# Kernel optimization log

Measured on AMD Instinct MI355X. Metric: run time of the kernel, lower is better.

## Reference

```python
"""One layer of a chunk-causal hybrid streaming-encoder trunk.

Inputs:  x (BATCH, SEQ, D_MODEL) float32 residual stream,
         c (BATCH, D_MODEL) float32 per-sequence conditioning vector,
         plus per-layer parameters stacked on a leading DEPTH axis.
Output:  (BATCH, SEQ, D_MODEL).

Layer = macaron half-step SwiGLU FFN -> parallel token mixer -> macaron half-step SwiGLU FFN.
Every sub-layer uses sandwich RMSNorm (pre + post) and adaLN shift/scale/gate from c.
Token mixer: one combined input projection feeding (A) a short gated depthwise conv
branch (LFM2 style) and (B) an HGRN2 gated linear recurrence with state expansion,
merged by per-channel sigmoid gates (Griffin style), then one output projection.
"""
import jax, jax.numpy as jnp
from jax import lax
import numpy as np

D_MODEL = 1024
BATCH = 8
SEQ = 8192
DEPTH = 1

CHUNK = 64
EPS = 1e-6
ADA_SLOTS = 9
N_NORMS = 6
D_FF = 2816
FFN_RES_W = 0.5
CONV_WIDTH = D_MODEL
CONV_K = 3
HG_HEADS = 8
HG_DK = D_MODEL // HG_HEADS
HG_DV = D_MODEL // HG_HEADS
HG_WIDTH = HG_HEADS * HG_DK
MIX_WIDTHS = (CONV_WIDTH, CONV_WIDTH, CONV_WIDTH,
              HG_WIDTH, HG_WIDTH, HG_WIDTH, HG_WIDTH,
              D_MODEL, D_MODEL)
MIX_IN = sum(MIX_WIDTHS)
MIX_SPLITS = tuple(int(v) for v in np.cumsum(MIX_WIDTHS)[:-1])


def _rmsnorm(x, g):
    xf = x.astype(jnp.float32)
    xf = xf * lax.rsqrt(jnp.mean(xf * xf, axis=-1, keepdims=True) + EPS)
    return (xf * g.astype(jnp.float32)).astype(x.dtype)


def _modulate(h, shift, scale):
    return h * (1.0 + scale[:, None, :]) + shift[:, None, :]


def _swiglu(h, w_in, w_out):
    a, b = jnp.split(h @ w_in, 2, axis=-1)
    return (jax.nn.silu(a) * b) @ w_out


def _short_conv(u, w, b):
    s = u.shape[1]
    up = jnp.pad(u, ((0, 0), (CONV_K - 1, 0), (0, 0)))
    y = b[None, None, :]
    for j in range(CONV_K):
        y = y + w[j][None, None, :] * up[:, j:j + s, :]
    return y


def _to_chunks(t):
    b, s, h, d = t.shape
    return t.reshape(b, s // CHUNK, CHUNK, h, d).transpose(1, 0, 3, 2, 4)


def _hgrn2_chunkwise(q, k, v, log_f):
    """S_t = diag(f_t) S_{t-1} + k_t v_t^T,  o_t = S_t^T q_t  (k_t = 1 - f_t).
    q, k, log_f: (B, S, H, DK); v: (B, S, H, DV). Returns (B, S, H, DV) float32."""
    bsz, s, h, _ = q.shape
    qc, kc, vc = _to_chunks(q), _to_chunks(k), _to_chunks(v)
    ac = jnp.cumsum(_to_chunks(log_f), axis=3)
    causal = jnp.tril(jnp.ones((CHUNK, CHUNK), dtype=bool))[:, :, None]

    def step(state, inp):
        q_i, k_i, v_i, a_i = inp
        o_inter = jnp.einsum('bhtk,bhkv->bhtv', q_i * jnp.exp(a_i), state)
        diff = a_i[:, :, :, None, :] - a_i[:, :, None, :, :]
        decay = jnp.exp(jnp.where(causal, diff, -jnp.inf))
        scores = jnp.einsum('bhtk,bhtsk,bhsk->bhts', q_i, decay, k_i)
        o_intra = jnp.einsum('bhts,bhsv->bhtv', scores, v_i)
        a_last = a_i[:, :, -1:, :]
        k_dec = k_i * jnp.exp(a_last - a_i)
        state = (jnp.exp(a_last[:, :, 0, :])[..., None] * state
                 + jnp.einsum('bhsk,bhsv->bhkv', k_dec, v_i))
        return state, o_inter + o_intra

    s0 = jnp.zeros((bsz, h, HG_DK, HG_DV), jnp.float32)
    _, oc = lax.scan(step, s0, (qc, kc, vc, ac))
    return oc.transpose(1, 0, 3, 2, 4).reshape(bsz, s, h, HG_DV)


def _mixer(h, w_mix_in, conv_w, conv_b, w_conv_out, hg_norm_g, lb, w_hg_out, w_mix_out):
    bsz, s, _ = h.shape
    u = h @ w_mix_in
    cb, cc, cv, hq, hf, hi, hg, ga, gb = jnp.split(u, MIX_SPLITS, axis=-1)

    ya = (cb * _short_conv(cc * cv, conv_w, conv_b)) @ w_conv_out

    hf32 = hf.astype(jnp.float32)
    lb32 = lb.astype(jnp.float32)
    log_f = jnp.logaddexp(jnp.log(lb32), jnp.log1p(-lb32) + jax.nn.log_sigmoid(hf32))
    k = -jnp.expm1(log_f)
    q = jax.nn.silu(hq.astype(jnp.float32))
    shp = (bsz, s, HG_HEADS, HG_DK)
    o = _hgrn2_chunkwise(q.reshape(shp), k.reshape(shp),
                         hi.astype(jnp.float32).reshape(bsz, s, HG_HEADS, HG_DV),
                         log_f.reshape(shp))
    o = _rmsnorm(o, hg_norm_g.reshape(HG_HEADS, HG_DV)).reshape(bsz, s, HG_WIDTH)
    o = (o * jax.nn.silu(hg.astype(jnp.float32))).astype(h.dtype)
    yb = o @ w_hg_out

    m = jax.nn.sigmoid(ga) * ya + jax.nn.sigmoid(gb) * yb
    return m @ w_mix_out


def setup_inputs(seed: int = 0) -> dict:
    key = jax.random.key(seed)
    ks = jax.random.split(key, 17)
    L, D = DEPTH, D_MODEL

    def nrm(k, shape, scale):
        return jax.random.normal(k, shape, jnp.float32) * scale

    return {
        "x": nrm(ks[0], (BATCH, SEQ, D), 1.0),
        "c": nrm(ks[1], (BATCH, D), 1.0),
        "w_ada": nrm(ks[2], (L, D, ADA_SLOTS * D), D ** -0.5),
        "b_ada": nrm(ks[3], (L, ADA_SLOTS * D), 0.02),
        "norm_gains": 1.0 + nrm(ks[4], (L, N_NORMS, D), 0.05),
        "w_ffn1_in": nrm(ks[5], (L, D, 2 * D_FF), D ** -0.5),
        "w_ffn1_out": nrm(ks[6], (L, D_FF, D), D_FF ** -0.5),
        "w_mix_in": nrm(ks[7], (L, D, MIX_IN), D ** -0.5),
        "conv_w": nrm(ks[8], (L, CONV_K, CONV_WIDTH), CONV_K ** -0.5),
        "conv_b": nrm(ks[9], (L, CONV_WIDTH), 0.02),
        "w_conv_out": nrm(ks[10], (L, CONV_WIDTH, D), CONV_WIDTH ** -0.5),
        "hg_norm_g": 1.0 + nrm(ks[11], (L, HG_WIDTH), 0.05),
        "lb_logits": nrm(ks[12], (L + 1, HG_WIDTH), 1.0),
        "w_hg_out": nrm(ks[13], (L, HG_WIDTH, D), HG_WIDTH ** -0.5),
        "w_mix_out": nrm(ks[14], (L, D, D), D ** -0.5),
        "w_ffn2_in": nrm(ks[15], (L, D, 2 * D_FF), D ** -0.5),
        "w_ffn2_out": nrm(ks[16], (L, D_FF, D), D_FF ** -0.5),
    }


def reference(x, c, w_ada, b_ada, norm_gains, w_ffn1_in, w_ffn1_out, w_mix_in, conv_w,
              conv_b, w_conv_out, hg_norm_g, lb_logits, w_hg_out, w_mix_out,
              w_ffn2_in, w_ffn2_out):
    lb_all = jnp.cumsum(jax.nn.softmax(lb_logits.astype(jnp.float32), axis=0), axis=0)
    lb_all = lb_all.astype(x.dtype)
    c_act = jax.nn.silu(c)
    for l in range(DEPTH):
        ada = c_act @ w_ada[l] + b_ada[l]
        sh1, sc1, g1, sh2, sc2, g2, sh3, sc3, g3 = jnp.split(ada, ADA_SLOTS, axis=-1)
        ng = norm_gains[l]

        h = _modulate(_rmsnorm(x, ng[0]), sh1, sc1)
        y = _rmsnorm(_swiglu(h, w_ffn1_in[l], w_ffn1_out[l]), ng[1])
        x = x + FFN_RES_W * g1[:, None, :] * y

        h = _modulate(_rmsnorm(x, ng[2]), sh2, sc2)
        y = _mixer(h, w_mix_in[l], conv_w[l], conv_b[l], w_conv_out[l], hg_norm_g[l],
                   lb_all[l], w_hg_out[l], w_mix_out[l])
        y = _rmsnorm(y, ng[3])
        x = x + g2[:, None, :] * y

        h = _modulate(_rmsnorm(x, ng[4]), sh3, sc3)
        y = _rmsnorm(_swiglu(h, w_ffn2_in[l], w_ffn2_out[l]), ng[5])
        x = x + FFN_RES_W * g3[:, None, :] * y
    return x
```

## Files before the change

kernel.hip:

```cpp
#include <hip/hip_runtime.h>
#include <hip/hip_cooperative_groups.h>
#include <cstdio>
#include <cstdint>
namespace cg = cooperative_groups;

#define LAS __attribute__((address_space(3)))
#define GAS __attribute__((address_space(1)))
template <class T> __device__ __forceinline__ T* as_global(T* p) { unsigned long long u = (unsigned long long)p; asm volatile("" : "+s"(u)); return (T*)(GAS T*)u; }
typedef unsigned short bf16_t;
typedef short bf16x8 __attribute__((ext_vector_type(8)));
typedef short s16x4 __attribute__((ext_vector_type(4)));
typedef float f32x4 __attribute__((ext_vector_type(4)));
typedef float f32x2 __attribute__((ext_vector_type(2)));
typedef unsigned u32x4 __attribute__((ext_vector_type(4)));
typedef unsigned u32x2 __attribute__((ext_vector_type(2)));

constexpr int D = 1024, NB = 8, SEQ = 8192, M = NB * SEQ, FF = 2816, NMIX = 9216;
constexpr int NG = 2, SG = SEQ / NG, MG = NB * SG, CH = 64, NCH = SG / CH;
constexpr float EPS = 1e-6f;
constexpr int NTHREADS = 512, NWAVES = 8;

constexpr size_t MiB = 1u << 20;
constexpr size_t WS_ADA = 0;
constexpr size_t WS_LB = 320 * 1024;
constexpr size_t WS_HALO = 384 * 1024;
constexpr size_t WS_PLOC = 512 * 1024;
constexpr size_t WS_SBUF = 1 * MiB;
constexpr size_t WS_CTL = 5 * MiB, CTL_BYTES = 65536;
constexpr size_t WS_W1IN = 6 * MiB, WS_W1OUT = 17 * MiB, WS_WMIX = 23 * MiB, WS_WCO = 41 * MiB, WS_WHO = 43 * MiB, WS_WMO = 45 * MiB, WS_W2IN = 47 * MiB, WS_W2OUT = 58 * MiB;
constexpr size_t WS_H1 = 64 * MiB, WS_ACT1 = 192 * MiB, WS_Y1 = 544 * MiB;
constexpr size_t WS_H2 = 64 * MiB;
constexpr size_t WS_CB = 192 * MiB, WS_P = 256 * MiB, WS_Q = 320 * MiB, WS_LF = 384 * MiB, WS_V = 448 * MiB, WS_GS = 512 * MiB, WS_SA = 576 * MiB, WS_SB = 640 * MiB, WS_O = 704 * MiB, WS_KK = 832 * MiB;
constexpr size_t WS_XB = 896 * MiB;
constexpr size_t WS_H3 = 192 * MiB, WS_ACT2 = 320 * MiB, WS_Y2 = 672 * MiB;
constexpr size_t WS_END = 1024 * MiB;

constexpr int LDS_BYTES = 158 * 1024;
constexpr int MISC_OFF = LDS_BYTES - 64;

__device__ __forceinline__ float bf2f(unsigned b) { return __uint_as_float(b << 16); }
__device__ __forceinline__ float bflo(unsigned w) { return __uint_as_float(w << 16); }
__device__ __forceinline__ float bfhi(unsigned w) { return __uint_as_float(w & 0xffff0000u); }
typedef __bf16 bf16v2 __attribute__((ext_vector_type(2)));
__device__ __forceinline__ unsigned cvt_pk_bf16(float lo, float hi) { const f32x2 v = {lo, hi}; const bf16v2 r = __builtin_convertvector(v, bf16v2); return __builtin_bit_cast(unsigned, r); }
__device__ __forceinline__ float fsigmoid(float x) { return __builtin_amdgcn_rcpf(1.0f + __expf(-x)); }
__device__ __forceinline__ float fsilu(float x) { return x * fsigmoid(x); }
__device__ __forceinline__ float wave_sum(float v) {
#pragma unroll
    for (int o = 1; o < 64; o <<= 1) v += __shfl_xor(v, o);
    return v;
}

namespace pg8 {
constexpr int BM = 256, BK = 64, HALF = 128, HTB = HALF * BK * 2, STAGE_BYTES = 8 * HTB, NXCD = 8, WGM = 16;
__host__ __device__ __forceinline__ int lds_byte(int r, int c) { const int st = (r >> 4) * 2 + (c >> 5), rr = r & 15, cc = c & 31, ob = rr * 64 + cc * 2; return st * 1024 + (ob ^ (((ob >> 9) & 1) << 5)); }
__host__ __device__ __forceinline__ void stage_rc(int b, int& R, int& C) { const int st = b / 1024, sb = b % 1024, swz = sb ^ (((sb >> 9) & 1) << 5); R = (st >> 1) * 16 + swz / 64; C = (st & 1) * 32 + (swz % 64) / 2; }
__host__ __device__ __forceinline__ int perm32(int rho) { const int n = rho >> 4, i = rho & 15; return 8 * (i >> 2) + 4 * n + (i & 3); }

struct Unit { int pm, pn; };
struct Gemm { const bf16_t* A; const bf16_t* Bt; int M, N, K; };

struct StaticOrder {
    int nM, nN, nwg, G, c;
    __host__ __device__ void init(int M_, int N_, int G_, int c_) { nM = M_ / BM; nN = N_ / BM; nwg = nM * nN; G = G_; c = c_; }
    __host__ __device__ bool next(int i, Unit& u) const {
        const long L = (long)i * G + c; if (L >= nwg) return false;
        int wgid = (int)L; { const int q = nwg / NXCD, r = nwg % NXCD, xcd = wgid % NXCD, off = wgid / NXCD; wgid = (xcd < r ? xcd * (q + 1) : r * (q + 1) + (xcd - r) * q) + off; }
        const int nig = WGM * nN, gid = wgid / nig, fm = gid * WGM, gsz = (nM - fm) < WGM ? (nM - fm) : WGM;
        u.pm = fm + ((wgid % nig) % gsz); u.pn = (wgid % nig) / gsz; return true;
    }
};

template <class Epi>
__device__ __forceinline__ void gemm_phase(LAS unsigned char* lds, const Gemm g, const StaticOrder& S, const Epi& E, const int tid) {
    const int wid = __builtin_amdgcn_readfirstlane(tid >> 6), lane = tid & 63, wr = wid >> 2, wc = wid & 3, fr = lane & 15, fq = lane >> 4;
    const int K = g.K, nt = K / BK;
    unsigned voffA[2], voffB[2];
#pragma unroll
    for (int i = 0; i < 2; ++i) { int R, C; stage_rc(tid * 16 + i * 8192, R, C); const int Rb = ((R & ~31) + perm32(R & 31));
        voffA[i] = (unsigned)(R * K + C) * 2u; voffB[i] = (unsigned)(Rb * K + C) * 2u; }
    const size_t kstep = (size_t)(BK * 2);
    const size_t hstep = (size_t)HALF * K * 2;
    const size_t tstep = 2 * hstep;
    const unsigned ldsw = (unsigned)wid * 1024u;
    const int aoff = lds_byte(wr * 64 + fr, fq * 8), boff = lds_byte(wc * 32 + fr, fq * 8);
#define PG8_SA(b, h) (((b) * 2 + (h)) * HTB)
#define PG8_SB(b, h) ((4 + (b) * 2 + (h)) * HTB)
#define PG8_STAGE(bufoff, gbase, voff) do { _Pragma("unroll") for (int _i = 0; _i < 2; ++_i) \
        __builtin_amdgcn_global_load_lds((const unsigned*)((const char*)(gbase) + (voff)[_i]), (LAS unsigned*)(lds + (bufoff) + ldsw + _i * 8192), 16, 0, 0); } while (0)
#define PG8_LDA(dst, b, h) do { _Pragma("unroll") for (int m = 0; m < 4; ++m) _Pragma("unroll") for (int k = 0; k < 2; ++k) dst[m][k] = *(const LAS bf16x8*)(lds + PG8_SA(b, h) + aoff + m * 2048 + k * 1024); } while (0)
#define PG8_LDB(dst, b, h) do { _Pragma("unroll") for (int n = 0; n < 2; ++n) _Pragma("unroll") for (int k = 0; k < 2; ++k) dst[n][k] = *(const LAS bf16x8*)(lds + PG8_SB(b, h) + boff + n * 2048 + k * 1024); } while (0)
#define PG8_MMA(ai, bj, At, Bt) do { __builtin_amdgcn_s_setprio(1); _Pragma("unroll") for (int m = 0; m < 4; ++m) _Pragma("unroll") for (int n = 0; n < 2; ++n) _Pragma("unroll") for (int k = 0; k < 2; ++k) \
        acc[ai][bj][m][n] = __builtin_amdgcn_mfma_f32_16x16x32_bf16(Bt[n][k], At[m][k], acc[ai][bj][m][n], 0, 0, 0); __builtin_amdgcn_s_setprio(0); } while (0)
#define PG8_WAIT_V(n) asm volatile("s_waitcnt vmcnt(" #n ")" ::: "memory")
#define PG8_WAIT_L(n) asm volatile("s_waitcnt lgkmcnt(" #n ")" ::: "memory")
#define PG8_BAR __builtin_amdgcn_s_barrier()
#define PG8_SCHED __builtin_amdgcn_sched_barrier(0)
    Unit cur, nxt; int ui = 0;
    if (!S.next(0, cur)) return;
    f32x4 acc[2][2][4][2];
#pragma unroll
    for (int a = 0; a < 2; ++a)
#pragma unroll
        for (int b = 0; b < 2; ++b)
#pragma unroll
            for (int m = 0; m < 4; ++m)
#pragma unroll
                for (int n = 0; n < 2; ++n) acc[a][b][m][n] = (f32x4){0.f, 0.f, 0.f, 0.f};
    bf16x8 At[4][2], B0[2][2], B1[2][2];
    const char* cA = (const char*)g.A + (size_t)cur.pm * tstep; const char* cB = (const char*)g.Bt + (size_t)cur.pn * tstep;
    PG8_STAGE(PG8_SB(0, 0), cB, voffB); PG8_STAGE(PG8_SB(0, 1), cB + hstep, voffB); PG8_STAGE(PG8_SA(0, 0), cA, voffA); PG8_STAGE(PG8_SA(0, 1), cA + hstep, voffA);
    if (wr == 1) PG8_BAR;
    PG8_WAIT_V(2); PG8_BAR;
    PG8_STAGE(PG8_SB(1, 0), cB + kstep, voffB); PG8_STAGE(PG8_SA(1, 0), cA + kstep, voffA); PG8_STAGE(PG8_SB(1, 1), cB + hstep + kstep, voffB);
    PG8_WAIT_V(6); PG8_BAR;
    for (;;) {
        const bool has_next = S.next(ui + 1, nxt);
        const char* nA = has_next ? (const char*)g.A + (size_t)nxt.pm * tstep : cA; const char* nB = has_next ? (const char*)g.Bt + (size_t)nxt.pn * tstep : cB;
        for (int t = 0; t < nt; t += 2) {
            const bool last = (t == nt - 2);
            const char* a1 = cA + (size_t)(t + 1) * kstep;
            const char* a2 = last ? nA : cA + (size_t)(t + 2) * kstep; const char* b2 = last ? nB : cB + (size_t)(t + 2) * kstep;
            const char* a3 = a2 + kstep; const char* b3 = b2 + kstep;
            PG8_LDB(B0, 0, 0); PG8_LDB(B1, 0, 1); PG8_SCHED; PG8_LDA(At, 0, 0); PG8_STAGE(PG8_SA(1, 1), a1 + hstep, voffA);
            PG8_WAIT_V(8); PG8_WAIT_L(0); PG8_BAR; PG8_MMA(0, 0, At, B0); PG8_MMA(0, 1, At, B1); PG8_BAR; PG8_SCHED;
            PG8_LDA(At, 0, 1); PG8_STAGE(PG8_SB(0, 0), b2, voffB); PG8_STAGE(PG8_SB(0, 1), b2 + hstep, voffB); PG8_STAGE(PG8_SA(0, 0), a2, voffA);
            PG8_WAIT_V(8); PG8_WAIT_L(0); PG8_BAR; PG8_MMA(1, 0, At, B0); PG8_MMA(1, 1, At, B1); PG8_BAR; PG8_SCHED;
            PG8_LDB(B0, 1, 0); PG8_LDB(B1, 1, 1); PG8_SCHED; PG8_LDA(At, 1, 0); PG8_STAGE(PG8_SA(0, 1), a2 + hstep, voffA);
            PG8_WAIT_V(8); PG8_WAIT_L(0); PG8_BAR; PG8_MMA(0, 0, At, B0); PG8_MMA(0, 1, At, B1); PG8_BAR; PG8_SCHED;
            PG8_LDA(At, 1, 1); PG8_STAGE(PG8_SB(1, 0), b3, voffB); PG8_STAGE(PG8_SB(1, 1), b3 + hstep, voffB); PG8_STAGE(PG8_SA(1, 0), a3, voffA);
            PG8_WAIT_V(8); PG8_WAIT_L(0); PG8_BAR; PG8_MMA(1, 0, At, B0); PG8_MMA(1, 1, At, B1); PG8_BAR; PG8_SCHED;
        }
        if (wr == 0) PG8_BAR;
        E(acc, cur, wr, wc, fr, fq);
        if (!has_next) break;
#pragma unroll
        for (int a = 0; a < 2; ++a)
#pragma unroll
            for (int b = 0; b < 2; ++b)
#pragma unroll
                for (int m = 0; m < 4; ++m)
#pragma unroll
                    for (int n = 0; n < 2; ++n) acc[a][b][m][n] = (f32x4){0.f, 0.f, 0.f, 0.f};
        cur = nxt; cA = nA; cB = nB; ++ui;
        if (wr == 1) PG8_BAR;
    }
    PG8_WAIT_V(0);
    PG8_BAR;
#undef PG8_SA
#undef PG8_SB
#undef PG8_STAGE
#undef PG8_LDA
#undef PG8_LDB
#undef PG8_MMA
#undef PG8_WAIT_V
#undef PG8_WAIT_L
#undef PG8_BAR
#undef PG8_SCHED
}

typedef f32x4 AccT[2][2][4][2];

struct EpiStore {
    bf16_t* O; int ldc;
    __device__ __forceinline__ void operator()(const AccT& acc, const Unit& u, int wr, int wc, int fr, int fq) const {
        const int row0 = u.pm * BM + wr * 64 + fr, col0 = u.pn * BM + wc * 32 + 8 * fq;
#pragma unroll
        for (int ai = 0; ai < 2; ++ai)
#pragma unroll
            for (int m = 0; m < 4; ++m) { bf16_t* rowp = O + (size_t)(row0 + ai * HALF + m * 16) * ldc + col0;
#pragma unroll
                for (int bj = 0; bj < 2; ++bj) { const f32x4 v0 = acc[ai][bj][m][0], v1 = acc[ai][bj][m][1];
                    u32x4 w; w.x = cvt_pk_bf16(v0[0], v0[1]); w.y = cvt_pk_bf16(v0[2], v0[3]); w.z = cvt_pk_bf16(v1[0], v1[1]); w.w = cvt_pk_bf16(v1[2], v1[3]);
                    __builtin_nontemporal_store(w, (u32x4*)(rowp + bj * HALF)); } }
    }
};
struct EpiSwiGLU {
    bf16_t* O; int ldc;
    __device__ __forceinline__ void operator()(const AccT& acc, const Unit& u, int wr, int wc, int fr, int fq) const {
        const int row0 = u.pm * BM + wr * 64 + fr, col0 = u.pn * HALF + wc * 32 + 8 * fq;
#pragma unroll
        for (int ai = 0; ai < 2; ++ai)
#pragma unroll
            for (int m = 0; m < 4; ++m) { bf16_t* rowp = O + (size_t)(row0 + ai * HALF + m * 16) * ldc + col0;
                float r[8];
#pragma unroll
                for (int n = 0; n < 2; ++n)
#pragma unroll
                    for (int j = 0; j < 4; ++j) { const float a = acc[ai][0][m][n][j], b = acc[ai][1][m][n][j]; r[n * 4 + j] = fsilu(a) * b; }
                u32x4 w; w.x = cvt_pk_bf16(r[0], r[1]); w.y = cvt_pk_bf16(r[2], r[3]); w.z = cvt_pk_bf16(r[4], r[5]); w.w = cvt_pk_bf16(r[6], r[7]);
                __builtin_nontemporal_store(w, (u32x4*)rowp); }
    }
};
template <int MODE> struct EpiGate {
    bf16_t* SA; const bf16_t* SB;
    __device__ __forceinline__ void operator()(const AccT& acc, const Unit& u, int wr, int wc, int fr, int fq) const {
        const int row0 = u.pm * BM + wr * 64 + fr, col0 = u.pn * BM + wc * 32 + 8 * fq;
#pragma unroll
        for (int ai = 0; ai < 2; ++ai)
#pragma unroll
            for (int m = 0; m < 4; ++m) { const size_t off = (size_t)(row0 + ai * HALF + m * 16) * D + col0;
#pragma unroll
                for (int bj = 0; bj < 2; ++bj) { const f32x4 v0 = acc[ai][bj][m][0], v1 = acc[ai][bj][m][1];
                    const u32x4 s = *(const u32x4*)(SA + off + bj * HALF);
                    float r[8];
                    if (MODE == 0) {
                        r[0] = bflo(s.x) * v0[0]; r[1] = bfhi(s.x) * v0[1]; r[2] = bflo(s.y) * v0[2]; r[3] = bfhi(s.y) * v0[3];
                        r[4] = bflo(s.z) * v1[0]; r[5] = bfhi(s.z) * v1[1]; r[6] = bflo(s.w) * v1[2]; r[7] = bfhi(s.w) * v1[3];
                    } else {
                        const u32x4 t = *(const u32x4*)(SB + off + bj * HALF);
                        r[0] = bflo(s.x) + bflo(t.x) * v0[0]; r[1] = bfhi(s.x) + bfhi(t.x) * v0[1]; r[2] = bflo(s.y) + bflo(t.y) * v0[2]; r[3] = bfhi(s.y) + bfhi(t.y) * v0[3];
                        r[4] = bflo(s.z) + bflo(t.z) * v1[0]; r[5] = bfhi(s.z) + bfhi(t.z) * v1[1]; r[6] = bflo(s.w) + bflo(t.w) * v1[2]; r[7] = bfhi(s.w) + bfhi(t.w) * v1[3];
                    }
                    u32x4 w; w.x = cvt_pk_bf16(r[0], r[1]); w.y = cvt_pk_bf16(r[2], r[3]); w.z = cvt_pk_bf16(r[4], r[5]); w.w = cvt_pk_bf16(r[6], r[7]);
                    *(u32x4*)(SA + off + bj * HALF) = w; } }
    }
};
struct EpiMix {
    bf16_t *CB, *P, *Q, *LF, *V, *GS, *SA, *SB; const float* lb; bf16_t* KK;
    template <int TYPE>
    __device__ __forceinline__ void tile(bf16_t* O, const AccT& acc, int row0, int colbase) const {
#pragma unroll
        for (int bj = 0; bj < 2; ++bj) { const int col = colbase + bj * HALF;
            float lbv[8];
            if (TYPE == 3) { const f32x4 l0 = *(const f32x4*)(lb + col), l1 = *(const f32x4*)(lb + col + 4);
#pragma unroll
                for (int j = 0; j < 4; ++j) { lbv[j] = l0[j]; lbv[4 + j] = l1[j]; } }
#pragma unroll
            for (int ai = 0; ai < 2; ++ai)
#pragma unroll
                for (int m = 0; m < 4; ++m) { float r[8];
#pragma unroll
                    for (int n = 0; n < 2; ++n)
#pragma unroll
                        for (int j = 0; j < 4; ++j) { const float x = acc[ai][bj][m][n][j]; float y;
                            if (TYPE == 0) y = x; else if (TYPE == 1) y = fsilu(x); else if (TYPE == 2) y = fsigmoid(x);
                            else { const float l = lbv[n * 4 + j], sg = fsigmoid(x); y = __logf(l + (1.0f - l) * sg); }
                            r[n * 4 + j] = y; }
                    u32x4 w; w.x = cvt_pk_bf16(r[0], r[1]); w.y = cvt_pk_bf16(r[2], r[3]); w.z = cvt_pk_bf16(r[4], r[5]); w.w = cvt_pk_bf16(r[6], r[7]);
                    __builtin_nontemporal_store(w, (u32x4*)(O + (size_t)(row0 + ai * HALF + m * 16) * D + col)); } }
    }
    __device__ __forceinline__ void operator()(const AccT& acc, const Unit& u, int wr, int wc, int fr, int fq) const {
        const int row0 = u.pm * BM + wr * 64 + fr, pn = u.pn;
        if (pn >= 4 && pn < 12) {
            const int col0 = (pn - 4) * HALF + wc * 32 + 8 * fq;
#pragma unroll
            for (int ai = 0; ai < 2; ++ai)
#pragma unroll
                for (int m = 0; m < 4; ++m) { float r[8];
#pragma unroll
                    for (int n = 0; n < 2; ++n)
#pragma unroll
                        for (int j = 0; j < 4; ++j) r[n * 4 + j] = acc[ai][0][m][n][j] * acc[ai][1][m][n][j];
                    u32x4 w; w.x = cvt_pk_bf16(r[0], r[1]); w.y = cvt_pk_bf16(r[2], r[3]); w.z = cvt_pk_bf16(r[4], r[5]); w.w = cvt_pk_bf16(r[6], r[7]);
                    __builtin_nontemporal_store(w, (u32x4*)(P + (size_t)(row0 + ai * HALF + m * 16) * D + col0)); }
            return;
        }
        const int colbase = (pn & 3) * BM + wc * 32 + 8 * fq;
        if (pn < 4) tile<0>(CB, acc, row0, colbase);
        else if (pn < 16) tile<1>(Q, acc, row0, colbase);
        else if (pn < 20) tile<3>(LF, acc, row0, colbase);
        else if (pn < 24) tile<0>(V, acc, row0, colbase);
        else if (pn < 28) tile<1>(GS, acc, row0, colbase);
        else if (pn < 32) tile<2>(SA, acc, row0, colbase);
        else tile<2>(SB, acc, row0, colbase);
    }
};
}

struct Args { const float* in[17]; float* out; unsigned char* ws; };
enum { I_X = 0, I_C, I_WADA, I_BADA, I_NG, I_W1IN, I_W1OUT, I_WMIX, I_CONVW, I_CONVB, I_WCO, I_HGG, I_LBL, I_WHO, I_WMO, I_W2IN, I_W2OUT };

struct Ctx { int tid, lane, wave, G, bid; unsigned char* ws; };
__device__ __forceinline__ Ctx mkctx(unsigned char* ws_in) {
    Ctx c; int t = threadIdx.x; asm volatile("" : "+v"(t)); c.tid = t; c.lane = t & 63; c.wave = __builtin_amdgcn_readfirstlane(t >> 6);
    int g = gridDim.x; asm volatile("" : "+s"(g)); c.G = g; int b = blockIdx.x; asm volatile("" : "+s"(b)); c.bid = b;
    unsigned char* w = ws_in; asm volatile("" : "+s"(w)); c.ws = as_global(w); return c;
}

__device__ __forceinline__ int map_row(int mode, int n0) {
    if (mode == 1) { const int half = n0 >= FF ? 1 : 0; const int j = n0 - half * FF; return (j >> 7) * 256 + half * 128 + (j & 127); }
    if (mode == 2) { const int s = n0 >> 10, j = n0 & 1023; if (s == 1 || s == 2) return (4 + (j >> 7)) * 256 + (s - 1) * 128 + (j & 127); return n0; }
    return n0;
}
__device__ __forceinline__ void p0_transpose_item(const float* W, int K, int N, bf16_t* WT, int mode, LAS float* scr, int item, int lane) {
    const int nblk = N / 32, kb = item / nblk, nb = item % nblk, k0 = 64 * kb, n0 = 32 * nb;
    const int drow = map_row(mode, n0);
    float wv[32];
#pragma unroll
    for (int i = 0; i < 32; ++i) wv[i] = W[(size_t)(k0 + 2 * i + (lane >> 5)) * N + n0 + (lane & 31)];
#pragma unroll
    for (int i = 0; i < 32; ++i) scr[(2 * i + (lane >> 5)) * 33 + (lane & 31)] = wv[i];
    asm volatile("s_waitcnt lgkmcnt(0)" ::: "memory");
    const int c = lane & 7;
#pragma unroll
    for (int j = 0; j < 4; ++j) { const int n = (lane >> 3) + 8 * j; const LAS float* s = scr + (8 * c) * 33 + n;
        u32x4 o; o.x = cvt_pk_bf16(s[0 * 33], s[1 * 33]); o.y = cvt_pk_bf16(s[2 * 33], s[3 * 33]); o.z = cvt_pk_bf16(s[4 * 33], s[5 * 33]); o.w = cvt_pk_bf16(s[6 * 33], s[7 * 33]);
        *(u32x4*)(WT + (size_t)(drow + n) * K + k0 + 8 * c) = o; }
    asm volatile("s_waitcnt lgkmcnt(0)" ::: "memory");
}

__device__ __forceinline__ void p0_prologue(const Args& a, LAS unsigned char* lds, const Ctx& cx) {
    unsigned char* ws = cx.ws;
    const int G = cx.G, tid = cx.tid, wave = cx.wave, lane = cx.lane, bid = cx.bid;
    {
        LAS float* sc = (LAS float*)lds;
        LAS float* red = (LAS float*)(lds + 32768);
        for (int i = tid; i < NB * D; i += NTHREADS) sc[i] = fsilu(a.in[I_C][i]);
        __syncthreads();
        const float* wada = a.in[I_WADA];
        float* ada = (float*)(ws + WS_ADA);
        for (int nb = bid; nb < 9 * D / 64; nb += G) {
            const int n = nb * 64 + lane, k0 = wave * 128;
            float acc[8];
#pragma unroll
            for (int b = 0; b < 8; ++b) acc[b] = 0.f;
#pragma unroll 16
            for (int kk = 0; kk < 128; ++kk) { const float wv = wada[(size_t)(k0 + kk) * (9 * D) + n];
#pragma unroll
                for (int b = 0; b < 8; ++b) acc[b] += sc[b * D + k0 + kk] * wv; }
#pragma unroll
            for (int b = 0; b < 8; ++b) red[(wave * 8 + b) * 64 + lane] = acc[b];
            __syncthreads();
            { const int b = tid >> 6; float s = 0.f;
#pragma unroll
              for (int w = 0; w < 8; ++w) s += red[(w * 8 + b) * 64 + lane];
              ada[b * (9 * D) + n] = s + a.in[I_BADA][n]; }
            __syncthreads();
        }
    }
    if (bid == G - 1) {
        float* lbo = (float*)(ws + WS_LB); const float* ll = a.in[I_LBL];
        for (int c = tid; c < D; c += NTHREADS) lbo[c] = 1.0f / (1.0f + expf(ll[D + c] - ll[c]));
    }
    __syncthreads();
    LAS float* scr = (LAS float*)(lds + 49152 + wave * 8704);
    const int gw = bid * NWAVES + wave, NGW = G * NWAVES;
    constexpr int I_FI = (D / 64) * (2 * FF / 32), I_FO = (FF / 64) * (D / 32), I_MI = (D / 64) * (NMIX / 32), I_SQ = (D / 64) * (D / 32);
    constexpr int NITEMS = 2 * I_FI + 2 * I_FO + I_MI + 3 * I_SQ;
    for (int it = gw; it < NITEMS; it += NGW) {
        int r = it;
        if (r < I_MI) { p0_transpose_item(a.in[I_WMIX], D, NMIX, (bf16_t*)(ws + WS_WMIX), 2, scr, r, lane); continue; } r -= I_MI;
        if (r < I_FI) { p0_transpose_item(a.in[I_W1IN], D, 2 * FF, (bf16_t*)(ws + WS_W1IN), 1, scr, r, lane); continue; } r -= I_FI;
        if (r < I_FI) { p0_transpose_item(a.in[I_W2IN], D, 2 * FF, (bf16_t*)(ws + WS_W2IN), 1, scr, r, lane); continue; } r -= I_FI;
        if (r < I_FO) { p0_transpose_item(a.in[I_W1OUT], FF, D, (bf16_t*)(ws + WS_W1OUT), 0, scr, r, lane); continue; } r -= I_FO;
        if (r < I_FO) { p0_transpose_item(a.in[I_W2OUT], FF, D, (bf16_t*)(ws + WS_W2OUT), 0, scr, r, lane); continue; } r -= I_FO;
        if (r < I_SQ) { p0_transpose_item(a.in[I_WCO], D, D, (bf16_t*)(ws + WS_WCO), 0, scr, r, lane); continue; } r -= I_SQ;
        if (r < I_SQ) { p0_transpose_item(a.in[I_WHO], D, D, (bf16_t*)(ws + WS_WHO), 0, scr, r, lane); continue; } r -= I_SQ;
        p0_transpose_item(a.in[I_WMO], D, D, (bf16_t*)(ws + WS_WMO), 0, scr, r, lane);
    }
}

__device__ __forceinline__ int gm_row(int m) { return ((m >> 12) & 1) * MG + (m >> 13) * SG + (m & (SG - 1)); }

__device__ __forceinline__ void normmod_phase(const float* x, const float* ng, const float* ada, int shslot, int scslot, bf16_t* H, const Ctx& cx) {
    const int wave = cx.wave, lane = cx.lane; const int gw = cx.bid * NWAVES + wave, NGW = cx.G * NWAVES;
    constexpr int RB = 4;
    for (int m4 = gw; m4 < M / RB; m4 += NGW) {
        const int m0 = m4 * RB, b = m0 >> 13;
        f32x4 v[RB][4];
#pragma unroll
        for (int r = 0; r < RB; ++r) { const f32x4* xr = (const f32x4*)(x + (size_t)(m0 + r) * D) + lane;
#pragma unroll
            for (int j = 0; j < 4; ++j) v[r][j] = xr[64 * j]; }
        float rstd[RB];
#pragma unroll
        for (int r = 0; r < RB; ++r) { float s = 0.f;
#pragma unroll
            for (int j = 0; j < 4; ++j) s += (v[r][j].x * v[r][j].x + v[r][j].y * v[r][j].y) + (v[r][j].z * v[r][j].z + v[r][j].w * v[r][j].w);
            rstd[r] = rsqrtf(wave_sum(s) * (1.f / D) + EPS); }
        const float* sh = ada + (size_t)b * 9 * D + shslot * D; const float* sc = ada + (size_t)b * 9 * D + scslot * D;
#pragma unroll
        for (int j = 0; j < 4; ++j) { const int c = 4 * lane + 256 * j;
            const f32x4 gv = *(const f32x4*)(ng + c), scv = *(const f32x4*)(sc + c), shv = *(const f32x4*)(sh + c);
            const f32x4 mul = gv * (scv + 1.0f);
#pragma unroll
            for (int r = 0; r < RB; ++r) { const f32x4 h = v[r][j] * rstd[r] * mul + shv;
                u32x2 w; w.x = cvt_pk_bf16(h.x, h.y); w.y = cvt_pk_bf16(h.z, h.w); ((u32x2*)(H + (size_t)(m0 + r) * D) + lane)[64 * j] = w; } }
    }
}

template <bool HAS_NEXT, bool Y_GM, bool H_GM, bool XIN_BF, bool XOUT_BF>
__device__ __forceinline__ void res_phase(const bf16_t* Y, const void* xin_, void* xout_, float wres, const float* ada, int gslot, const float* ng_post,
                                          const float* ng_pre, int shslot, int scslot, bf16_t* H, const Ctx& cx) {
    const int wave = cx.wave, lane = cx.lane; const int gw = cx.bid * NWAVES + wave, NGW = cx.G * NWAVES;
    constexpr int RB = XIN_BF ? 4 : 2;
    for (int m4 = gw; m4 < M / RB; m4 += NGW) {
        const int m0 = m4 * RB, b = m0 >> 13;
        const size_t y0 = Y_GM ? (size_t)gm_row(m0) : (size_t)m0;
        u32x2 yw[RB][4]; f32x4 xv[RB][4];
#pragma unroll
        for (int r = 0; r < RB; ++r) { const u32x2* yr = (const u32x2*)(Y + (y0 + r) * D) + lane;
#pragma unroll
            for (int j = 0; j < 4; ++j) { yw[r][j] = yr[64 * j];
                if (XIN_BF) { const u32x2 xw = ((const u32x2*)((const bf16_t*)xin_ + (size_t)(m0 + r) * D) + lane)[64 * j]; xv[r][j] = (f32x4){bflo(xw.x), bfhi(xw.x), bflo(xw.y), bfhi(xw.y)}; }
                else xv[r][j] = ((const f32x4*)((const float*)xin_ + (size_t)(m0 + r) * D) + lane)[64 * j]; } }
        float rstd[RB];
#pragma unroll
        for (int r = 0; r < RB; ++r) { float s = 0.f;
#pragma unroll
            for (int j = 0; j < 4; ++j) { const f32x4 y = (f32x4){bflo(yw[r][j].x), bfhi(yw[r][j].x), bflo(yw[r][j].y), bfhi(yw[r][j].y)}; s += (y.x * y.x + y.y * y.y) + (y.z * y.z + y.w * y.w); }
            rstd[r] = rsqrtf(wave_sum(s) * (1.f / D) + EPS) * wres; }
        const float* gp = ada + (size_t)b * 9 * D + gslot * D;
        float s2[RB];
#pragma unroll
        for (int r = 0; r < RB; ++r) s2[r] = 0.f;
#pragma unroll
        for (int j = 0; j < 4; ++j) { const int c = 4 * lane + 256 * j;
            const f32x4 gn = *(const f32x4*)(gp + c) * *(const f32x4*)(ng_post + c);
#pragma unroll
            for (int r = 0; r < RB; ++r) { const f32x4 y = (f32x4){bflo(yw[r][j].x), bfhi(yw[r][j].x), bflo(yw[r][j].y), bfhi(yw[r][j].y)};
                const f32x4 xn = xv[r][j] + gn * (y * rstd[r]); xv[r][j] = xn;
                if (XOUT_BF) { u32x2 xw; xw.x = cvt_pk_bf16(xn.x, xn.y); xw.y = cvt_pk_bf16(xn.z, xn.w); ((u32x2*)((bf16_t*)xout_ + (size_t)(m0 + r) * D) + lane)[64 * j] = xw; }
                else ((f32x4*)((float*)xout_ + (size_t)(m0 + r) * D) + lane)[64 * j] = xn;
                s2[r] += (xn.x * xn.x + xn.y * xn.y) + (xn.z * xn.z + xn.w * xn.w); } }
        if (HAS_NEXT) {
            float rstd2[RB];
#pragma unroll
            for (int r = 0; r < RB; ++r) rstd2[r] = rsqrtf(wave_sum(s2[r]) * (1.f / D) + EPS);
            const float* sh = ada + (size_t)b * 9 * D + shslot * D; const float* sc = ada + (size_t)b * 9 * D + scslot * D;
            const size_t h0 = H_GM ? (size_t)gm_row(m0) : (size_t)m0;
#pragma unroll
            for (int j = 0; j < 4; ++j) { const int c = 4 * lane + 256 * j;
                const f32x4 gv = *(const f32x4*)(ng_pre + c), scv = *(const f32x4*)(sc + c), shv = *(const f32x4*)(sh + c);
                const f32x4 mul = gv * (scv + 1.0f);
#pragma unroll
                for (int r = 0; r < RB; ++r) { const f32x4 h = xv[r][j] * rstd2[r] * mul + shv;
                    u32x2 w; w.x = cvt_pk_bf16(h.x, h.y); w.y = cvt_pk_bf16(h.z, h.w); ((u32x2*)(H + (h0 + r) * D) + lane)[64 * j] = w; } }
        }
    }
}

__device__ __forceinline__ void conv_phase(bf16_t* CB, const bf16_t* P, bf16_t* HALO, const float* cw, const float* cbias, int g, const Ctx& cx) {
    const int wave = cx.wave, lane = cx.lane; const int gw = cx.bid * NWAVES + wave, NGW = cx.G * NWAVES;
    constexpr int RB = 4;
    for (int r4 = gw; r4 < MG / RB; r4 += NGW) {
        const int r0 = r4 * RB, b = r0 >> 12, t0 = r0 & (SG - 1);
        u32x4 cb[RB][2], p[RB + 2][2];
#pragma unroll
        for (int j = 0; j < 2; ++j) { const int c = 8 * lane + 512 * j;
#pragma unroll
            for (int r = 0; r < RB; ++r) { cb[r][j] = *(const u32x4*)(CB + (size_t)(r0 + r) * D + c); p[r + 2][j] = *(const u32x4*)(P + (size_t)(r0 + r) * D + c); }
            if (t0 >= 2) { p[0][j] = *(const u32x4*)(P + (size_t)(r0 - 2) * D + c); p[1][j] = *(const u32x4*)(P + (size_t)(r0 - 1) * D + c); }
            else if (g > 0) { p[0][j] = *(const u32x4*)(HALO + (size_t)(b * 2 + 0) * D + c); p[1][j] = *(const u32x4*)(HALO + (size_t)(b * 2 + 1) * D + c); }
            else { p[0][j] = (u32x4){0u, 0u, 0u, 0u}; p[1][j] = (u32x4){0u, 0u, 0u, 0u}; } }
        if (g == 0 && t0 == SG - RB) {
#pragma unroll
            for (int j = 0; j < 2; ++j) { const int c = 8 * lane + 512 * j;
                *(u32x4*)(HALO + (size_t)(b * 2 + 0) * D + c) = p[RB][j]; *(u32x4*)(HALO + (size_t)(b * 2 + 1) * D + c) = p[RB + 1][j]; } }
#pragma unroll
        for (int j = 0; j < 2; ++j) { const int c = 8 * lane + 512 * j;
            float w0[8], w1[8], w2[8], bs[8];
#pragma unroll
            for (int h = 0; h < 2; ++h) { const f32x4 a0 = *(const f32x4*)(cw + c + 4 * h), a1 = *(const f32x4*)(cw + D + c + 4 * h), a2 = *(const f32x4*)(cw + 2 * D + c + 4 * h), bb = *(const f32x4*)(cbias + c + 4 * h);
#pragma unroll
                for (int e = 0; e < 4; ++e) { w0[4 * h + e] = a0[e]; w1[4 * h + e] = a1[e]; w2[4 * h + e] = a2[e]; bs[4 * h + e] = bb[e]; } }
#pragma unroll
            for (int r = 0; r < RB; ++r) {
                const unsigned cbw[4] = {cb[r][j].x, cb[r][j].y, cb[r][j].z, cb[r][j].w}, p0w[4] = {p[r + 2][j].x, p[r + 2][j].y, p[r + 2][j].z, p[r + 2][j].w},
                               p1w[4] = {p[r + 1][j].x, p[r + 1][j].y, p[r + 1][j].z, p[r + 1][j].w}, p2w[4] = {p[r][j].x, p[r][j].y, p[r][j].z, p[r][j].w};
                float r8[8];
#pragma unroll
                for (int e = 0; e < 4; ++e) {
                    r8[2 * e] = bflo(cbw[e]) * (w0[2 * e] * bflo(p2w[e]) + w1[2 * e] * bflo(p1w[e]) + w2[2 * e] * bflo(p0w[e]) + bs[2 * e]);
                    r8[2 * e + 1] = bfhi(cbw[e]) * (w0[2 * e + 1] * bfhi(p2w[e]) + w1[2 * e + 1] * bfhi(p1w[e]) + w2[2 * e + 1] * bfhi(p0w[e]) + bs[2 * e + 1]);
                }
                u32x4 w; w.x = cvt_pk_bf16(r8[0], r8[1]); w.y = cvt_pk_bf16(r8[2], r8[3]); w.z = cvt_pk_bf16(r8[4], r8[5]); w.w = cvt_pk_bf16(r8[6], r8[7]);
                *(u32x4*)(CB + (size_t)(r0 + r) * D + c) = w; } }
    }
}

__device__ __forceinline__ void og_phase(const float* O, const bf16_t* GS, const float* gain, bf16_t* OG, const Ctx& cx) {
    const int wave = cx.wave, lane = cx.lane; const int gw = cx.bid * NWAVES + wave, NGW = cx.G * NWAVES;
    constexpr int RB = 4;
    const int c = 16 * lane;
    for (int r4 = gw; r4 < MG / RB; r4 += NGW) {
        const int r0 = r4 * RB;
        f32x4 o[RB][4]; u32x4 gsv[RB][2]; u32x4 ow_[RB][2];
#pragma unroll
        for (int r = 0; r < RB; ++r) { const bf16_t* op = (const bf16_t*)O + (size_t)(r0 + r) * D + c;
            ow_[r][0] = *(const u32x4*)op; ow_[r][1] = *(const u32x4*)(op + 8);
            gsv[r][0] = *(const u32x4*)(GS + (size_t)(r0 + r) * D + c); gsv[r][1] = *(const u32x4*)(GS + (size_t)(r0 + r) * D + c + 8); }
        f32x4 gn[4];
#pragma unroll
        for (int j = 0; j < 4; ++j) gn[j] = *(const f32x4*)(gain + c + 4 * j);
#pragma unroll
        for (int r = 0; r < RB; ++r) { float s = 0.f;
            { const unsigned w8[8] = {ow_[r][0].x, ow_[r][0].y, ow_[r][0].z, ow_[r][0].w, ow_[r][1].x, ow_[r][1].y, ow_[r][1].z, ow_[r][1].w};
#pragma unroll
              for (int j = 0; j < 4; ++j) o[r][j] = (f32x4){bflo(w8[2 * j]), bfhi(w8[2 * j]), bflo(w8[2 * j + 1]), bfhi(w8[2 * j + 1])}; }
#pragma unroll
            for (int j = 0; j < 4; ++j) s += (o[r][j].x * o[r][j].x + o[r][j].y * o[r][j].y) + (o[r][j].z * o[r][j].z + o[r][j].w * o[r][j].w);
            s += __shfl_xor(s, 1); s += __shfl_xor(s, 2); s += __shfl_xor(s, 4);
            const float rstd = rsqrtf(s * (1.f / 128.f) + EPS);
            const unsigned gw4[8] = {gsv[r][0].x, gsv[r][0].y, gsv[r][0].z, gsv[r][0].w, gsv[r][1].x, gsv[r][1].y, gsv[r][1].z, gsv[r][1].w};
            unsigned ow[8];
#pragma unroll
            for (int j = 0; j < 4; ++j) {
                const float a0 = o[r][j].x * rstd * gn[j].x * bflo(gw4[2 * j]), a1 = o[r][j].y * rstd * gn[j].y * bfhi(gw4[2 * j]);
                const float a2 = o[r][j].z * rstd * gn[j].z * bflo(gw4[2 * j + 1]), a3 = o[r][j].w * rstd * gn[j].w * bfhi(gw4[2 * j + 1]);
                ow[2 * j] = cvt_pk_bf16(a0, a1); ow[2 * j + 1] = cvt_pk_bf16(a2, a3); }
            *(u32x4*)(OG + (size_t)(r0 + r) * D + c) = (u32x4){ow[0], ow[1], ow[2], ow[3]};
            *(u32x4*)(OG + (size_t)(r0 + r) * D + c + 8) = (u32x4){ow[4], ow[5], ow[6], ow[7]}; }
    }
}

namespace scan {
constexpr int SQB = 272;
constexpr int SVB = 144;
constexpr int L_QD = 0, L_QT = L_QD + 64 * SQB, L_KT0 = L_QT + 64 * SQB, L_KT1 = L_KT0 + 32 * SQB, L_ST = L_KT1 + 64 * SQB, L_VT = L_ST + 2 * 32 * SQB,
              L_TQ = L_VT + 2 * 32 * SVB, L_TK = L_TQ + 64 * SQB, L_TL = L_TK + 64 * SQB, L_END = L_TL + 64 * SQB;
static_assert(L_END <= MISC_OFF, "scan LDS map");
#define LBAR() do { asm volatile("s_waitcnt lgkmcnt(0)" ::: "memory"); __builtin_amdgcn_s_barrier(); asm volatile("" ::: "memory"); } while (0)
#define MF(a, b, c) __builtin_amdgcn_mfma_f32_16x16x32_bf16((a), (b), (c), 0, 0, 0)

__device__ __forceinline__ void scan_phase(LAS unsigned char* lds, const bf16_t* Qb, const bf16_t* LFb, const bf16_t* KKb, const bf16_t* Vb, float* Ob, float* SBUF, int g, const Ctx& cx) {
    const int tid = cx.tid, w = cx.wave, lane = cx.lane;
    const int l15 = lane & 15, quad = lane >> 4;
    const f32x4 Z4 = (f32x4){0.f, 0.f, 0.f, 0.f};
    for (int unit = cx.bid; unit < 256; unit += cx.G) {
        const int xcd = unit & 7, jj0 = unit >> 3, vs = jj0 & 3, bh = xcd * 8 + (jj0 >> 2), b = bh >> 3, h = bh & 7;
// ... 541 lines not shown
```

Baseline: 4.572 ms.

## Tune GEMM pipeline waits per epilogue, shrink group width, compact load offsets

Several GEMM-pipeline tweaks. The workgroup group size WGM for tile ordering drops from 16 to 8, which changes L2 reuse. The per-thread load offsets are folded into a single register plus a constant step. Epilogues gain a RELAX flag: the SwiGLU GEMM drains all loads in the prologue and peels the first K iteration with looser vmcnt waits, trying to cut stall time at tile start. The lane index is also recomputed through an opaque asm before the epilogue, to reduce register pressure across the main loop. These changes alter memory ordering and carry a correctness risk if the vmcnt counts do not match the loads actually in flight.

```diff
diff --git a/kernel.hip b/kernel.hip
--- a/kernel.hip
+++ b/kernel.hip
@@ -52,7 +52,7 @@
 }
 
 namespace pg8 {
-constexpr int BM = 256, BK = 64, HALF = 128, HTB = HALF * BK * 2, STAGE_BYTES = 8 * HTB, NXCD = 8, WGM = 16;
+constexpr int BM = 256, BK = 64, HALF = 128, HTB = HALF * BK * 2, STAGE_BYTES = 8 * HTB, NXCD = 8, WGM = 8;
 __host__ __device__ __forceinline__ int lds_byte(int r, int c) { const int st = (r >> 4) * 2 + (c >> 5), rr = r & 15, cc = c & 31, ob = rr * 64 + cc * 2; return st * 1024 + (ob ^ (((ob >> 9) & 1) << 5)); }
 __host__ __device__ __forceinline__ void stage_rc(int b, int& R, int& C) { const int st = b / 1024, sb = b % 1024, swz = sb ^ (((sb >> 9) & 1) << 5); R = (st >> 1) * 16 + swz / 64; C = (st & 1) * 32 + (swz % 64) / 2; }
 __host__ __device__ __forceinline__ int perm32(int rho) { const int n = rho >> 4, i = rho & 15; return 8 * (i >> 2) + 4 * n + (i & 3); }
@@ -75,10 +75,9 @@
 __device__ __forceinline__ void gemm_phase(LAS unsigned char* lds, const Gemm g, const StaticOrder& S, const Epi& E, const int tid) {
     const int wid = __builtin_amdgcn_readfirstlane(tid >> 6), lane = tid & 63, wr = wid >> 2, wc = wid & 3, fr = lane & 15, fq = lane >> 4;
     const int K = g.K, nt = K / BK;
-    unsigned voffA[2], voffB[2];
-#pragma unroll
-    for (int i = 0; i < 2; ++i) { int R, C; stage_rc(tid * 16 + i * 8192, R, C); const int Rb = ((R & ~31) + perm32(R & 31));
-        voffA[i] = (unsigned)(R * K + C) * 2u; voffB[i] = (unsigned)(Rb * K + C) * 2u; }
+    unsigned voffA, voffB;
+    { int R, C; stage_rc(tid * 16, R, C); const int Rb = ((R & ~31) + perm32(R & 31)); voffA = (unsigned)(R * K + C) * 2u; voffB = (unsigned)(Rb * K + C) * 2u; }
+    const size_t pstep = (size_t)64 * K * 2;
     const size_t kstep = (size_t)(BK * 2);
     const size_t hstep = (size_t)HALF * K * 2;
     const size_t tstep = 2 * hstep;
@@ -87,7 +86,7 @@
 #define PG8_SA(b, h) (((b) * 2 + (h)) * HTB)
 #define PG8_SB(b, h) ((4 + (b) * 2 + (h)) * HTB)
 #define PG8_STAGE(bufoff, gbase, voff) do { _Pragma("unroll") for (int _i = 0; _i < 2; ++_i) \
-        __builtin_amdgcn_global_load_lds((const unsigned*)((const char*)(gbase) + (voff)[_i]), (LAS unsigned*)(lds + (bufoff) + ldsw + _i * 8192), 16, 0, 0); } while (0)
+        __builtin_amdgcn_global_load_lds((const unsigned*)((const char*)(gbase) + _i * pstep + (voff)), (LAS unsigned*)(lds + (bufoff) + ldsw + _i * 8192), 16, 0, 0); } while (0)
 #define PG8_LDA(dst, b, h) do { _Pragma("unroll") for (int m = 0; m < 4; ++m) _Pragma("unroll") for (int k = 0; k < 2; ++k) dst[m][k] = *(const LAS bf16x8*)(lds + PG8_SA(b, h) + aoff + m * 2048 + k * 1024); } while (0)
 #define PG8_LDB(dst, b, h) do { _Pragma("unroll") for (int n = 0; n < 2; ++n) _Pragma("unroll") for (int k = 0; k < 2; ++k) dst[n][k] = *(const LAS bf16x8*)(lds + PG8_SB(b, h) + boff + n * 2048 + k * 1024); } while (0)
 #define PG8_MMA(ai, bj, At, Bt) do { __builtin_amdgcn_s_setprio(1); _Pragma("unroll") for (int m = 0; m < 4; ++m) _Pragma("unroll") for (int n = 0; n < 2; ++n) _Pragma("unroll") for (int k = 0; k < 2; ++k) \
@@ -113,26 +112,33 @@
     if (wr == 1) PG8_BAR;
     PG8_WAIT_V(2); PG8_BAR;
     PG8_STAGE(PG8_SB(1, 0), cB + kstep, voffB); PG8_STAGE(PG8_SA(1, 0), cA + kstep, voffA); PG8_STAGE(PG8_SB(1, 1), cB + hstep + kstep, voffB);
-    PG8_WAIT_V(6); PG8_BAR;
+    if constexpr (Epi::RELAX) PG8_WAIT_V(0); else PG8_WAIT_V(6);
+    PG8_BAR;
     for (;;) {
         const bool has_next = S.next(ui + 1, nxt);
         const char* nA = has_next ? (const char*)g.A + (size_t)nxt.pm * tstep : cA; const char* nB = has_next ? (const char*)g.Bt + (size_t)nxt.pn * tstep : cB;
-        for (int t = 0; t < nt; t += 2) {
-            const bool last = (t == nt - 2);
-            const char* a1 = cA + (size_t)(t + 1) * kstep;
-            const char* a2 = last ? nA : cA + (size_t)(t + 2) * kstep; const char* b2 = last ? nB : cB + (size_t)(t + 2) * kstep;
-            const char* a3 = a2 + kstep; const char* b3 = b2 + kstep;
-            PG8_LDB(B0, 0, 0); PG8_LDB(B1, 0, 1); PG8_SCHED; PG8_LDA(At, 0, 0); PG8_STAGE(PG8_SA(1, 1), a1 + hstep, voffA);
-            PG8_WAIT_V(8); PG8_WAIT_L(0); PG8_BAR; PG8_MMA(0, 0, At, B0); PG8_MMA(0, 1, At, B1); PG8_BAR; PG8_SCHED;
-            PG8_LDA(At, 0, 1); PG8_STAGE(PG8_SB(0, 0), b2, voffB); PG8_STAGE(PG8_SB(0, 1), b2 + hstep, voffB); PG8_STAGE(PG8_SA(0, 0), a2, voffA);
-            PG8_WAIT_V(8); PG8_WAIT_L(0); PG8_BAR; PG8_MMA(1, 0, At, B0); PG8_MMA(1, 1, At, B1); PG8_BAR; PG8_SCHED;
-            PG8_LDB(B0, 1, 0); PG8_LDB(B1, 1, 1); PG8_SCHED; PG8_LDA(At, 1, 0); PG8_STAGE(PG8_SA(0, 1), a2 + hstep, voffA);
-            PG8_WAIT_V(8); PG8_WAIT_L(0); PG8_BAR; PG8_MMA(0, 0, At, B0); PG8_MMA(0, 1, At, B1); PG8_BAR; PG8_SCHED;
-            PG8_LDA(At, 1, 1); PG8_STAGE(PG8_SB(1, 0), b3, voffB); PG8_STAGE(PG8_SB(1, 1), b3 + hstep, voffB); PG8_STAGE(PG8_SA(1, 0), a3, voffA);
-            PG8_WAIT_V(8); PG8_WAIT_L(0); PG8_BAR; PG8_MMA(1, 0, At, B0); PG8_MMA(1, 1, At, B1); PG8_BAR; PG8_SCHED;
+#define PG8_KBODY(t, W1, W2, LASTOK) do { \
+            const bool last = (LASTOK) && ((t) == nt - 2); \
+            const char* a1 = cA + (size_t)((t) + 1) * kstep; \
+            const char* a2 = last ? nA : cA + (size_t)((t) + 2) * kstep; const char* b2 = last ? nB : cB + (size_t)((t) + 2) * kstep; \
+            const char* a3 = a2 + kstep; const char* b3 = b2 + kstep; \
+            PG8_LDB(B0, 0, 0); PG8_LDB(B1, 0, 1); PG8_SCHED; PG8_LDA(At, 0, 0); PG8_STAGE(PG8_SA(1, 1), a1 + hstep, voffA); \
+            W1; PG8_WAIT_L(0); PG8_BAR; PG8_MMA(0, 0, At, B0); PG8_MMA(0, 1, At, B1); PG8_BAR; PG8_SCHED; \
+            PG8_LDA(At, 0, 1); PG8_STAGE(PG8_SB(0, 0), b2, voffB); PG8_STAGE(PG8_SB(0, 1), b2 + hstep, voffB); PG8_STAGE(PG8_SA(0, 0), a2, voffA); \
+            W2; PG8_WAIT_L(0); PG8_BAR; PG8_MMA(1, 0, At, B0); PG8_MMA(1, 1, At, B1); PG8_BAR; PG8_SCHED; \
+            PG8_LDB(B0, 1, 0); PG8_LDB(B1, 1, 1); PG8_SCHED; PG8_LDA(At, 1, 0); PG8_STAGE(PG8_SA(0, 1), a2 + hstep, voffA); \
+            PG8_WAIT_V(8); PG8_WAIT_L(0); PG8_BAR; PG8_MMA(0, 0, At, B0); PG8_MMA(0, 1, At, B1); PG8_BAR; PG8_SCHED; \
+            PG8_LDA(At, 1, 1); PG8_STAGE(PG8_SB(1, 0), b3, voffB); PG8_STAGE(PG8_SB(1, 1), b3 + hstep, voffB); PG8_STAGE(PG8_SA(1, 0), a3, voffA); \
+            PG8_WAIT_V(8); PG8_WAIT_L(0); PG8_BAR; PG8_MMA(1, 0, At, B0); PG8_MMA(1, 1, At, B1); PG8_BAR; PG8_SCHED; } while (0)
+        if constexpr (Epi::RELAX) {
+            if constexpr (Epi::NS_MIN >= 16) PG8_KBODY(0, PG8_WAIT_V(24), PG8_WAIT_V(24), false); else PG8_KBODY(0, PG8_WAIT_V(16), PG8_WAIT_V(16), false);
+            for (int t = 2; t < nt; t += 2) PG8_KBODY(t, PG8_WAIT_V(8), PG8_WAIT_V(8), true);
+        } else {
+            for (int t = 0; t < nt; t += 2) PG8_KBODY(t, PG8_WAIT_V(8), PG8_WAIT_V(8), true);
         }
+#undef PG8_KBODY
         if (wr == 0) PG8_BAR;
-        E(acc, cur, wr, wc, fr, fq);
+        { int tl_ = tid; asm volatile("" : "+v"(tl_)); E(acc, cur, wr, wc, tl_ & 15, (tl_ & 63) >> 4); }
         if (!has_next) break;
 #pragma unroll
         for (int a = 0; a < 2; ++a)
@@ -162,6 +168,7 @@
 typedef f32x4 AccT[2][2][4][2];
 
 struct EpiStore {
+    static constexpr int NS_MIN = 16; static constexpr bool RELAX = false;
     bf16_t* O; int ldc;
     __device__ __forceinline__ void operator()(const AccT& acc, const Unit& u, int wr, int wc, int fr, int fq) const {
         const int row0 = u.pm * BM + wr * 64 + fr, col0 = u.pn * BM + wc * 32 + 8 * fq;
@@ -176,6 +183,7 @@
     }
 };
 struct EpiSwiGLU {
+    static constexpr int NS_MIN = 8; static constexpr bool RELAX = true;
     bf16_t* O; int ldc;
     __device__ __forceinline__ void operator()(const AccT& acc, const Unit& u, int wr, int wc, int fr, int fq) const {
         const int row0 = u.pm * BM + wr * 64 + fr, col0 = u.pn * HALF + wc * 32 + 8 * fq;
@@ -193,6 +201,7 @@
     }
 };
 template <int MODE> struct EpiGate {
+    static constexpr int NS_MIN = 16; static constexpr bool RELAX = false;
     bf16_t* SA; const bf16_t* SB;
     __device__ __forceinline__ void operator()(const AccT& acc, const Unit& u, int wr, int wc, int fr, int fq) const {
         const int row0 = u.pm * BM + wr * 64 + fr, col0 = u.pn * BM + wc * 32 + 8 * fq;
@@ -217,6 +226,7 @@
     }
 };
 struct EpiMix {
+    static constexpr int NS_MIN = 8; static constexpr bool RELAX = false;
     bf16_t *CB, *P, *Q, *LF, *V, *GS, *SA, *SB; const float* lb; bf16_t* KK;
     template <int TYPE>
     __device__ __forceinline__ void tile(bf16_t* O, const AccT& acc, int row0, int colbase) const {
```

Result: no change. 4.510 ms (-1.3%).
